# Kernel tuning notes

Measured on AMD Instinct MI355X. Metric: run time of the kernel, lower is better.

Reference implementation:

```python
"""Hybrid bidirectional encoder layer (Hymba-style parallel head groups).

One combined input projection feeds two token-mixer head groups that read the
same residual-stream input:
  A) grouped-query attention (8 query heads / 2 kv heads, head_dim 64) with
     per-head RMS-normalised q/k and 2-D axial rotary positions over a
     (ROWS x GRID_W) token grid, bidirectional, swept in 128-query blocks;
  B) bidirectional HGRN2 gated linear recurrence with state expansion
     (4 heads, 128x128 state per head), forget gate with learned per-layer
     lower bound, chunkwise form, forward + backward scans summed.
Each branch carries its own SiLU gate path (Mamba-style widening) from the
combined projection. Branch outputs are concatenated over head groups and
passed through one output projection. DeepNorm post-norm residual:
  x <- LayerNorm(alpha * x + sublayer(x)).

Inputs:  x (BATCH, SEQ, D_MODEL) float32 plus stacked per-layer weights.
Output:  (BATCH, SEQ, D_MODEL).
"""
import jax, jax.numpy as jnp
from jax import lax
import numpy as np

D_MODEL = 1024
BATCH = 8
SEQ = 4096
DEPTH = 1

GRID_W = 64
MIX_WIDTH = 1024
ATTN_WIDTH = 512
HEAD_DIM = 64
N_Q_HEADS = ATTN_WIDTH // HEAD_DIM
N_KV_HEADS = 2
KV_WIDTH = N_KV_HEADS * HEAD_DIM
AXIS_DIM = HEAD_DIM // 2
ROPE_THETA = 10000.0
Q_BLOCK = 128
HG_WIDTH = 512
HG_EXPAND = 128
HG_HEADS = HG_WIDTH // HG_EXPAND
HG_CHUNK = 64
RMS_EPS = 1e-6
LN_EPS = 1e-5
DEEPNORM_ALPHA = (2 * DEPTH) ** 0.25
DEEPNORM_BETA = (8 * DEPTH) ** -0.25
IN_SIZES = (ATTN_WIDTH, KV_WIDTH, KV_WIDTH, ATTN_WIDTH,
            HG_WIDTH, HG_WIDTH, HG_WIDTH, HG_WIDTH, HG_WIDTH)
IN_WIDTH = sum(IN_SIZES)


def rms_norm(x, w):
    xf = x.astype(jnp.float32)
    y = xf * lax.rsqrt(jnp.mean(xf * xf, axis=-1, keepdims=True) + RMS_EPS)
    return y * w.astype(jnp.float32)


def layer_norm(x, w, b):
    xf = x.astype(jnp.float32)
    mu = jnp.mean(xf, axis=-1, keepdims=True)
    xc = xf - mu
    var = jnp.mean(xc * xc, axis=-1, keepdims=True)
    return xc * lax.rsqrt(var + LN_EPS) * w.astype(jnp.float32) + b.astype(jnp.float32)


def axial_rope_tables(seq_len):
    rows = seq_len // GRID_W
    row = jnp.repeat(jnp.arange(rows, dtype=jnp.int32), GRID_W).astype(jnp.float32)
    col = jnp.tile(jnp.arange(GRID_W, dtype=jnp.int32), rows).astype(jnp.float32)
    inv = ROPE_THETA ** (-jnp.arange(0, AXIS_DIM, 2, dtype=jnp.float32) / AXIS_DIM)
    ang_r = row[:, None] * inv[None, :]
    ang_c = col[:, None] * inv[None, :]
    return jnp.cos(ang_r), jnp.sin(ang_r), jnp.cos(ang_c), jnp.sin(ang_c)


def _rotate(x, cos, sin):
    x1, x2 = jnp.split(x, 2, axis=-1)
    c = cos[:, None, :]
    s = sin[:, None, :]
    return jnp.concatenate([x1 * c - x2 * s, x2 * c + x1 * s], axis=-1)


def axial_rope(x, tabs):
    cos_r, sin_r, cos_c, sin_c = tabs
    x_row, x_col = jnp.split(x, 2, axis=-1)
    return jnp.concatenate([_rotate(x_row, cos_r, sin_r), _rotate(x_col, cos_c, sin_c)], axis=-1)


def block_attention(q, k, v):
    B, S = q.shape[0], q.shape[1]
    nb = S // Q_BLOCK
    G = N_Q_HEADS // N_KV_HEADS
    qb = q.reshape(B, nb, Q_BLOCK, N_KV_HEADS, G, HEAD_DIM).transpose(1, 0, 2, 3, 4, 5)
    scale = HEAD_DIM ** -0.5

    def one_block(qblk):
        s = jnp.einsum('bqhgd,bkhd->bhgqk', qblk, k).astype(jnp.float32) * scale
        p = jax.nn.softmax(s, axis=-1).astype(v.dtype)
        return jnp.einsum('bhgqk,bkhd->bqhgd', p, v)

    o = lax.map(one_block, qb)
    return o.transpose(1, 0, 2, 3, 4, 5).reshape(B, S, N_Q_HEADS * HEAD_DIM)


def hgrn2_chunk_scan(q, logf, i):
    B, T, H, K = q.shape
    V = i.shape[-1]
    N = T // HG_CHUNK
    q = q.reshape(B, N, HG_CHUNK, H, K)
    logf = logf.reshape(B, N, HG_CHUNK, H, K)
    i = i.reshape(B, N, HG_CHUNK, H, V)
    k = -jnp.expm1(logf)
    b = jnp.cumsum(logf, axis=2)
    b_last = b[:, :, -1:]
    b_mid = b[:, :, HG_CHUNK // 2:HG_CHUNK // 2 + 1]
    qm = q * jnp.exp(b - b_mid)
    km = k * jnp.exp(b_mid - b)
    A = jnp.einsum('bnthk,bnshk->bnhts', qm, km)
    tril = jnp.tril(jnp.ones((HG_CHUNK, HG_CHUNK), dtype=bool))
    A = jnp.where(tril, A, 0.0)
    o_intra = jnp.einsum('bnhts,bnshv->bnthv', A, i)
    U = jnp.einsum('bnshk,bnshv->bnhkv', k * jnp.exp(b_last - b), i)
    decay = jnp.exp(b_last[:, :, 0])

    def step(S, inp):
        d, u = inp
        return d[..., None] * S + u, S

    S0 = jnp.zeros((B, H, K, V), jnp.float32)
    _, S_prev = lax.scan(step, S0, (decay.swapaxes(0, 1), U.swapaxes(0, 1)))
    o_inter = jnp.einsum('bnthk,nbhkv->bnthv', q * jnp.exp(b), S_prev)
    return (o_intra + o_inter).reshape(B, T, H, V)


def hgrn2_bidirectional(q, i, z_fwd, z_bwd, lb):
    B, S = q.shape[0], q.shape[1]
    heads = lambda a: a.astype(jnp.float32).reshape(B, S, HG_HEADS, HG_EXPAND)
    qh = heads(jax.nn.silu(q.astype(jnp.float32))) * (HG_EXPAND ** -0.5)
    ih = heads(i)
    lbh = lb.reshape(2, HG_HEADS, HG_EXPAND)
    logf_f = jnp.log(lbh[0] + (1.0 - lbh[0]) * jax.nn.sigmoid(heads(z_fwd)))
    logf_b = jnp.log(lbh[1] + (1.0 - lbh[1]) * jax.nn.sigmoid(heads(z_bwd)))
    o_f = hgrn2_chunk_scan(qh, logf_f, ih)
    o_b = hgrn2_chunk_scan(qh[:, ::-1], logf_b[:, ::-1], ih[:, ::-1])[:, ::-1]
    return o_f + o_b


def setup_inputs(seed: int = 0) -> dict:
    key = jax.random.key(seed)
    ks = jax.random.split(key, 12)
    f32 = jnp.float32
    x = jax.random.normal(ks[0], (BATCH, SEQ, D_MODEL), f32)
    col_scale = jnp.concatenate([
        jnp.full((s,), DEEPNORM_BETA if idx in (2, 5) else 1.0, f32)
        for idx, s in enumerate(IN_SIZES)])
    w_in = jax.random.normal(ks[1], (DEPTH, D_MODEL, IN_WIDTH), f32) * (D_MODEL ** -0.5) * col_scale
    q_norm_w = 1.0 + 0.02 * jax.random.normal(ks[2], (DEPTH, HEAD_DIM), f32)
    k_norm_w = 1.0 + 0.02 * jax.random.normal(ks[3], (DEPTH, HEAD_DIM), f32)
    attn_norm_w = 1.0 + 0.02 * jax.random.normal(ks[4], (DEPTH, ATTN_WIDTH), f32)
    hg_lb_logits = 0.1 * jax.random.normal(ks[5], (2, DEPTH + 1, HG_WIDTH), f32)
    hg_norm_w = 1.0 + 0.02 * jax.random.normal(ks[6], (DEPTH, HG_EXPAND), f32)
    w_out = jax.random.normal(ks[7], (DEPTH, MIX_WIDTH, D_MODEL), f32) * (MIX_WIDTH ** -0.5) * DEEPNORM_BETA
    ln_w = 1.0 + 0.02 * jax.random.normal(ks[8], (DEPTH, D_MODEL), f32)
    ln_b = 0.02 * jax.random.normal(ks[9], (DEPTH, D_MODEL), f32)
    return {"x": x, "w_in": w_in, "q_norm_w": q_norm_w, "k_norm_w": k_norm_w,
            "attn_norm_w": attn_norm_w, "hg_lb_logits": hg_lb_logits, "hg_norm_w": hg_norm_w,
            "w_out": w_out, "ln_w": ln_w, "ln_b": ln_b}


def reference(x, w_in, q_norm_w, k_norm_w, attn_norm_w, hg_lb_logits, hg_norm_w, w_out, ln_w, ln_b):
    B, S = x.shape[0], x.shape[1]
    dt = x.dtype
    tabs = axial_rope_tables(S)
    lb_all = jnp.cumsum(jax.nn.softmax(hg_lb_logits.astype(jnp.float32), axis=1), axis=1)
    splits = [int(v) for v in np.cumsum(IN_SIZES)[:-1]]
    for l in range(DEPTH):
        proj = jnp.einsum('bsd,de->bse', x, w_in[l])
        aq, ak, av, ag, hq, hi, hff, hfb, hg = jnp.split(proj, splits, axis=-1)
        q = rms_norm(aq.reshape(B, S, N_Q_HEADS, HEAD_DIM), q_norm_w[l])
        k = rms_norm(ak.reshape(B, S, N_KV_HEADS, HEAD_DIM), k_norm_w[l])
        q = axial_rope(q, tabs).astype(dt)
        k = axial_rope(k, tabs).astype(dt)
        v = av.reshape(B, S, N_KV_HEADS, HEAD_DIM)
        attn = block_attention(q, k, v)
        attn_branch = rms_norm(attn, attn_norm_w[l]) * jax.nn.silu(ag.astype(jnp.float32))
        o = hgrn2_bidirectional(hq, hi, hff, hfb, lb_all[:, l, :])
        o = rms_norm(o, hg_norm_w[l]).reshape(B, S, HG_WIDTH)
        hg_branch = o * jax.nn.silu(hg.astype(jnp.float32))
        mix = jnp.concatenate([attn_branch, hg_branch], axis=-1).astype(dt)
        y = jnp.einsum('bse,ed->bsd', mix, w_out[l])
        x = layer_norm(DEEPNORM_ALPHA * x + y, ln_w[l], ln_b[l]).astype(dt)
    return x
```

## Files before the change

### kernel.hip

```cpp
#include <hip/hip_runtime.h>
#include <hip/hip_cooperative_groups.h>
#include <stdint.h>
#include <stdio.h>

namespace cg = cooperative_groups;

#ifndef ONE_LAUNCH
#define ONE_LAUNCH 1
#endif
#ifndef PROBE_P0
#define PROBE_P0 0
#endif
#ifndef PROBE_MIX
#define PROBE_MIX 0
#endif
#ifndef PROBE_P1
#define PROBE_P1 0
#endif
#ifndef PROBE_HG
#define PROBE_HG 0
#endif
#ifndef PROBE_AT
#define PROBE_AT 0
#endif
// ... 190 lines not shown
  GEMM_SUB(9, ra0, rb0, ra1, rb1)
  GEMM_SUB(10, ra1, rb1, ra2, rb2)
  GEMM_SUB(11, ra2, rb2, ra0, rb0)
  GEMM_SUB(12, ra0, rb0, ra1, rb1)
  GEMM_SUB(13, ra1, rb1, ra2, rb2)
  GEMM_SUB(14, ra2, rb2, ra0, rb0)
  GEMM_SUB(15, ra0, rb0, ra1, rb1)
#undef GEMM_SUB
#undef GEMM_COMPUTE
#undef GEMM_LOAD
#undef GEMM_STORE
}

struct XMap { int xcc, rank, nloc; };
__device__ __forceinline__ void p1_tile(const Params& p, char* smem, const int mt, const int nt) {
  const int lane = threadIdx.x & 63, w = threadIdx.x >> 6;
  const int wn = w & 1, wm = w >> 1;
  const int r0 = lane & 31, h0 = lane >> 5;
    f32x16 acc[2][2];
    {
      u32x4 ra0[4], rb0[4], ra1[4], rb1[4];
      gemm_issue(p.winT, p.xb, nt * 128, mt * 128, ra0, rb0, ra1, rb1);
      gemm_run(p.winT, p.xb, nt * 128, mt * 128, smem, acc, ra0, rb0, ra1, rb1);
    }
    {
    int r = r0, h = h0;
    asm volatile("" : "+v"(r), "+v"(h));
    u16* T = (u16*)smem;
    const int mbase = mt * 128 + wm * 64;
    if (nt <= 4) {
      const bool isq = nt < 4;
      const float* nw = isq ? p.q_norm_w : p.k_norm_w;
      const float sc = isq ? Q_PRESCALE : 1.0f;
#pragma unroll
      for (int b = 0; b < 2; ++b) {
        const int m = mbase + b * 32 + r;
        const int s = m & 4095;
        const int rp = s >> 6, cp = s & 63;
        float ss = 0.f;
#pragma unroll
        for (int a = 0; a < 2; ++a)
#pragma unroll
          for (int i = 0; i < 16; ++i) ss += acc[a][b][i] * acc[a][b][i];
        ss += __shfl_xor(ss, 32);
        const float rstd = rsqrtf(ss * (1.f / 64.f) + 1e-6f);
        u16* trow = T + (wm * 64 + b * 32 + r) * EP + wn * 64 + 4 * h;
#pragma unroll
        for (int a = 0; a < 2; ++a) {
          const int pos = a == 0 ? rp : cp;
          float y[16], o[16];
#pragma unroll
          for (int i = 0; i < 16; ++i) y[i] = acc[a][b][i] * rstd * nw[a * 32 + crow(i, h)];
#pragma unroll
          for (int i = 0; i < 8; ++i) {
            const float2 cs = p.rope[pos * 16 + crow(i, h)];
            o[i] = (y[i] * cs.x - y[i + 8] * cs.y) * sc;
            o[i + 8] = (y[i + 8] * cs.x + y[i] * cs.y) * sc;
          }
#pragma unroll
          for (int g = 0; g < 4; ++g) {
            u32x2 v; v.x = pack2(o[4 * g], o[4 * g + 1]); v.y = pack2(o[4 * g + 2], o[4 * g + 3]);
            *(u32x2*)(trow + a * 32 + 8 * g) = v;
          }
        }
      }
    } else if (nt == 5) {
#pragma unroll
      for (int b = 0; b < 2; ++b)
#pragma unroll
        for (int a = 0; a < 2; ++a)
#pragma unroll
          for (int i = 0; i < 16; ++i) T[(wn * 64 + a * 32 + crow(i, h)) * EP + wm * 64 + b * 32 + r] = f2bf(acc[a][b][i]);
    } else {
      const int gi = (nt - 6) >> 2;
      const int cb = ((nt - 6) & 3) * 128 + wn * 64;
#pragma unroll
      for (int b = 0; b < 2; ++b) {
        u16* trow = T + (wm * 64 + b * 32 + r) * EP + wn * 64 + 4 * h;
#pragma unroll
        for (int a = 0; a < 2; ++a)
#pragma unroll
          for (int g = 0; g < 4; ++g) {
            float v[4];
#pragma unroll
            for (int e = 0; e < 4; ++e) v[e] = acc[a][b][4 * g + e];
            u32x2 o;
            if (gi == 3 || gi == 4) {
              const float4 lb = *(const float4*)(p.lbv + (gi - 3) * 512 + cb + a * 32 + 8 * g + 4 * h);
              const float ox = __builtin_amdgcn_logf(lb.x + (1.f - lb.x) * __builtin_amdgcn_rcpf(1.f + __expf(-v[0])));
              const float oy = __builtin_amdgcn_logf(lb.y + (1.f - lb.y) * __builtin_amdgcn_rcpf(1.f + __expf(-v[1])));
              const float oz = __builtin_amdgcn_logf(lb.z + (1.f - lb.z) * __builtin_amdgcn_rcpf(1.f + __expf(-v[2])));
              const float ow = __builtin_amdgcn_logf(lb.w + (1.f - lb.w) * __builtin_amdgcn_rcpf(1.f + __expf(-v[3])));
              o.x = pack2h(ox, oy); o.y = pack2h(oz, ow);
            } else {
              if (gi == 0 || gi == 5) {
#pragma unroll
                for (int e = 0; e < 4; ++e) v[e] = silu_f(v[e]);
              } else if (gi == 1) {
#pragma unroll
                for (int e = 0; e < 4; ++e) v[e] = silu_f(v[e]) * HQ_SCALE;
              }
              o.x = pack2(v[0], v[1]); o.y = pack2(v[2], v[3]);
            }
            *(u32x2*)(trow + a * 32 + 8 * g) = o;
          }
      }
    }
    __syncthreads();
    {
      const int tid = threadIdx.x;
      const int ch = tid & 15, rw = tid >> 4;
      const int bi = (mt * 128) >> 12, s0 = (mt * 128) & 4095;
      u16* dbase; size_t rstride;
      if (nt < 4)       { dbase = p.q + ((size_t)(bi * 8 + nt * 2 + (ch >> 3)) * SEQ + s0) * 64 + (ch & 7) * 8; rstride = 64; }
      else if (nt == 4) { dbase = p.k + ((size_t)(bi * 2 + (ch >> 3)) * SEQ + s0) * 64 + (ch & 7) * 8; rstride = 64; }
      else if (nt == 5) { dbase = p.vT + (size_t)(bi * 2) * 64 * SEQ + s0 + ch * 8; rstride = SEQ; }
      else {
        const int gi = (nt - 6) >> 2;
        u16* gb = gi == 0 ? p.ga : gi == 1 ? p.hq : gi == 2 ? p.hi : gi == 3 ? p.lff : gi == 4 ? p.lfb : p.gh;
        dbase = gb + (size_t)(mt * 128) * 512 + ((nt - 6) & 3) * 128 + ch * 8; rstride = 512;
      }
#pragma unroll
      for (int j = 0; j < 8; ++j) {
        const int row = j * 16 + rw;
        const u32x4 v = *(const u32x4*)(T + row * EP + ch * 8);
        *(u32x4*)(dbase + (size_t)row * rstride) = v;
      }
    }
    }
}

__device__ void phase1(const Params& p, char* smem, int bid, int nblk, const XMap xm) {
  const int ntiles = xm.xcc >= 0 ? 704 : (MTOK / 128) * 22;
  const int tstep = xm.xcc >= 0 ? xm.nloc : nblk;
  for (int tile = xm.xcc >= 0 ? xm.rank : bid; tile < ntiles; tile += tstep) {
    int mt, j;
    if (xm.xcc >= 0) {
      int ml;
      if (tile < 512) { const int g = tile >> 8, rem = tile & 255, c = rem >> 6, q = rem & 63; ml = c * 8 + (q >> 3); j = g * 8 + (q & 7); }
      else { const int t2 = tile - 512, c = t2 / 48, q = t2 % 48; ml = c * 8 + q / 6; j = 16 + q % 6; }
      mt = xm.xcc * 32 + ml;
    } else { mt = tile / 22; j = tile % 22; }
    const int nt = j < 6 ? j : j + 4;
    p1_tile(p, smem, mt, nt);
  }
}

constexpr int AP = 72;
constexpr int ATT_LDS = 2 * 2 * 64 * AP * 2;
DI float fast_exp2(float x) { return __builtin_amdgcn_exp2f(x); }

__device__ void attn_item(const Params& p, char* smem, int item) {
  const int tid = threadIdx.x, lane = tid & 63, w = __builtin_amdgcn_readfirstlane(tid >> 6), r = lane & 31, h = lane >> 5;
  const int qb = item & 31, head = (item >> 5) & 7, bi = item >> 8;
  const int kvh = head >> 2;
  const int q0 = qb * 128 + w * 32;
  u16* sm = (u16*)smem;
  bf16x8 qf[4];
  {
    const u16* qp = p.q + ((size_t)(bi * 8 + head) * SEQ + q0 + r) * 64 + h * 8;
#pragma unroll
    for (int ks = 0; ks < 4; ++ks) qf[ks] = *(const bf16x8*)(qp + ks * 16);
  }
  const int lc = tid & 7, lr = tid >> 3;
  const u16* kg = p.k + (size_t)(bi * 2 + kvh) * SEQ * 64 + (size_t)lr * 64 + lc * 8;
  const u16* vg = p.vT + (size_t)(bi * 2 + kvh) * 64 * SEQ + (size_t)lr * SEQ + lc * 8;
  const int kw = lr * AP + lc * 8;
  const int vw = lr * AP + (lc >> 1) * 16 + (lc & 1) * 4;
  u32x4 rkA[2], rvA[2], rkB[2], rvB[2];
#define ATT_LOADK(RK, T) _Pragma("unroll") for (int j = 0; j < 2; ++j) RK[j] = *(const u32x4*)(kg + (size_t)((T) * 64 + j * 32) * 64);
#define ATT_LOADV(RV, T) _Pragma("unroll") for (int j = 0; j < 2; ++j) RV[j] = *(const u32x4*)(vg + (size_t)j * 32 * SEQ + (T) * 64);
#define ATT_STOREK(RK, S) _Pragma("unroll") for (int j = 0; j < 2; ++j) *(u32x4*)(sm + (S) * 64 * AP + kw + j * 32 * AP) = RK[j];
#define ATT_STOREV(RV, S) _Pragma("unroll") for (int j = 0; j < 2; ++j) { u16* vd = sm + (2 + (S)) * 64 * AP + vw + j * 32 * AP; *(u32x2*)(vd) = RV[j].xy; *(u32x2*)(vd + 8) = RV[j].zw; }
#define ATT_QK(DST, S)                                                                      \
  _Pragma("unroll") for (int kt2 = 0; kt2 < 2; ++kt2) {                                     \
    _Pragma("unroll") for (int i = 0; i < 16; ++i) DST[kt2][i] = MINIT;                     \
    _Pragma("unroll") for (int ks = 0; ks < 4; ++ks) {                                      \
      const bf16x8 kf = *(const bf16x8*)(sm + (S) * 64 * AP + (kt2 * 32 + r) * AP + ks * 16 + h * 8); \
      DST[kt2] = MFMA32(kf, qf[ks], DST[kt2]);                                              \
    }                                                                                       \
  }
  ATT_LOADK(rkA, 0) ATT_LOADV(rvA, 0)
  ATT_LOADK(rkB, 1)
  __syncthreads();
  ATT_STOREK(rkA, 0) ATT_STOREV(rvA, 0)
  ATT_STOREK(rkB, 1)
  ATT_LOADK(rkA, 2) ATT_LOADV(rvA, 1)
  __syncthreads();
  f32x16 o[2];
#pragma unroll
  for (int dt = 0; dt < 2; ++dt)
#pragma unroll
    for (int i = 0; i < 16; ++i) o[dt][i] = 0.f;
  float mrun = 0.f, lsum = 0.f;
  f32x16 sa[2], sb[2];
  { const float MINIT = 0.f; ATT_QK(sa, 0) }
  __syncthreads();
#define ATT_STEP(CUR, NXT, T, RKW, RVW, RKL, RVL)                                           \
  {                                                                                         \
    const int t_ = (T);                                                                     \
    if (t_ + 3 < 64) { ATT_LOADK(RKL, t_ + 3) }     \
    if (t_ + 2 < 64) { ATT_LOADV(RVL, t_ + 2) }                                             \
    const float mref_ = mrun;                    \
    float mx = CUR[0][0];                                                                   \
    _Pragma("unroll") for (int i = 1; i < 16; ++i) mx = fmaxf(mx, CUR[0][i]);               \
    _Pragma("unroll") for (int i = 0; i < 16; ++i) mx = fmaxf(mx, CUR[1][i]);               \
    mx = fmaxf(mx, __shfl_xor(mx, 32));                                                     \
    float shift = 0.f;                                                                      \
    if (t_ == 0 || __any(mx > 0.f)) {     \
      shift = t_ == 0 ? mx : fmaxf(mx, 0.f);                                                \
      const float al = fast_exp2(-shift);                                                   \
      lsum *= al;                                                                           \
      _Pragma("unroll") for (int dt = 0; dt < 2; ++dt)                                      \
        _Pragma("unroll") for (int i = 0; i < 16; ++i) o[dt][i] *= al;                      \
      mrun = mref_ + shift;                                                                 \
      _Pragma("unroll") for (int kt2 = 0; kt2 < 2; ++kt2)                                   \
        _Pragma("unroll") for (int i = 0; i < 16; ++i) CUR[kt2][i] -= shift;                \
    }                                                                                       \
    if (t_ + 1 < 64) { const float MINIT = -mrun; ATT_QK(NXT, (t_ + 1) & 1) }               \
    _Pragma("unroll") for (int kt2 = 0; kt2 < 2; ++kt2)                                     \
      _Pragma("unroll") for (int i = 0; i < 16; ++i) { const float e = fast_exp2(CUR[kt2][i]); CUR[kt2][i] = e; lsum += e; } \
    _Pragma("unroll") for (int s2 = 0; s2 < 4; ++s2) {                                      \
      u32x4 pk;                                                                             \
      pk.x = pack2(CUR[s2 >> 1][8 * (s2 & 1) + 0], CUR[s2 >> 1][8 * (s2 & 1) + 1]);         \
      pk.y = pack2(CUR[s2 >> 1][8 * (s2 & 1) + 2], CUR[s2 >> 1][8 * (s2 & 1) + 3]);         \
      pk.z = pack2(CUR[s2 >> 1][8 * (s2 & 1) + 4], CUR[s2 >> 1][8 * (s2 & 1) + 5]);         \
      pk.w = pack2(CUR[s2 >> 1][8 * (s2 & 1) + 6], CUR[s2 >> 1][8 * (s2 & 1) + 7]);         \
      const bf16x8 pf = __builtin_bit_cast(bf16x8, pk);                                     \
      _Pragma("unroll") for (int dt = 0; dt < 2; ++dt) {                                    \
        const bf16x8 vf = *(const bf16x8*)(sm + (2 + (t_ & 1)) * 64 * AP + (dt * 32 + r) * AP + s2 * 16 + h * 8); \
        o[dt] = MFMA32(vf, pf, o[dt]);                                                      \
      }                                                                                     \
    }                                                                                       \
    if (t_ + 2 < 64) { ATT_STOREK(RKW, t_ & 1) }                                            \
    if (t_ + 1 < 64) { ATT_STOREV(RVW, (t_ + 1) & 1) }                                      \
    __syncthreads();                                                                        \
  }
  for (int t = 0; t < 64; t += 2) {
    ATT_STEP(sa, sb, t, rkA, rvA, rkB, rvB)
    ATT_STEP(sb, sa, t + 1, rkB, rvB, rkA, rvA)
  }
#undef ATT_STEP
#undef ATT_QK
#undef ATT_LOADK
#undef ATT_LOADV
#undef ATT_STOREK
#undef ATT_STOREV
  lsum += __shfl_xor(lsum, 32);
  const float il = 1.f / lsum;
  u16* op = p.attn + ((size_t)bi * SEQ + q0 + r) * 512 + head * 64 + 4 * h;
#pragma unroll
  for (int dt = 0; dt < 2; ++dt)
#pragma unroll
    for (int g = 0; g < 4; ++g) {
      u32x2 v; v.x = pack2(o[dt][4 * g] * il, o[dt][4 * g + 1] * il); v.y = pack2(o[dt][4 * g + 2] * il, o[dt][4 * g + 3] * il);
      *(u32x2*)(op + dt * 32 + 8 * g) = v;
    }
}

constexpr int HQP = 136;
constexpr int HSP = 72;
constexpr int H_QM = 0;
constexpr int H_KM = H_QM + 64 * HQP * 2;
constexpr int H_KUT = H_KM + 64 * HQP * 2;
constexpr int H_IT = H_KUT + 128 * HSP * 2;
constexpr int H_F32 = H_IT + 128 * HSP * 2;
constexpr int HG_LDS = H_F32 + 7 * 128 * 4;

__device__ void hgrn_item(const Params& p, char* smem, int item) {
  const int tid = threadIdx.x, lane = tid & 63, w = __builtin_amdgcn_readfirstlane(tid >> 6), r = lane & 31, h = lane >> 5;
  const int dir = item & 1, hh = (item >> 1) & 3, bi = item >> 3;
  u16* QM = (u16*)(smem + H_QM);
  u16* KM = (u16*)(smem + H_KM);
  u16* AM = (u16*)(smem + H_KM);
  u16* KUT = (u16*)(smem + H_KUT);
  u16* IT = (u16*)(smem + H_IT);
  float* tot = (float*)(smem + H_F32);
  float* first2 = tot + 512;
  float* emid = tot + 640;
  float* dec = tot + 768;
  const u16* lf = dir ? p.lfb : p.lff;
  u16* og = dir ? p.ob : p.of;
  const int kp = lane;
  const int k16 = (2 * kp) & 15, grp = k16 >> 2;
  const int pk0 = ((2 * kp) & ~15) | ((grp == 1 ? 2 : grp == 2 ? 1 : grp) << 2) | ((2 * kp) & 3);
  const int tp = tid & 31, vc = (tid >> 5) * 16;
  f32x16 S[4];
#pragma unroll
  for (int a = 0; a < 4; ++a)
#pragma unroll
    for (int i = 0; i < 16; ++i) S[a][i] = 0.f;
  const size_t colb = (size_t)hh * 128;
  const unsigned olane = (unsigned)((dir ? 4 - 4 * h : 4 * h) * 1024 + (hh * 128 + w * 32 + r) * 2);
  uint32_t lgv[16], qv[16];
#define HG_LOAD(C)                                                                                   \
  {                                                                                                  \
    const int s0_ = dir ? SEQ - 64 * ((C) + 1) : 64 * (C);                                           \
    const size_t tb_ = (size_t)bi * SEQ + s0_;                                                       \
    _Pragma("unroll") for (int e = 0; e < 16; ++e) {                                                 \
      const int tau = 16 * w + e;                                                                    \
      const size_t tok = tb_ + (dir ? 63 - tau : tau);                                               \
      lgv[e] = *(const uint32_t*)((const char*)(lf + tok * 512 + colb) + (unsigned)(kp * 4));        \
      qv[e] = *(const uint32_t*)((const char*)(p.hq + tok * 512 + colb) + (unsigned)(kp * 4));       \
    }                                                                                                \
  }
  HG_LOAD(0)
  __syncthreads();
  for (int c0 = 0; c0 < 64 * (1 + PROBE_HG); ++c0) {
    const int c = c0 & 63;
#if PROBE_HG
    if (c0 == 64) {
#pragma unroll
      for (int a = 0; a < 4; ++a)
#pragma unroll
        for (int i = 0; i < 16; ++i) S[a][i] = 0.f;
    }
#endif
    const int s0 = dir ? SEQ - 64 * (c + 1) : 64 * c;
    const size_t tb = (size_t)bi * SEQ + s0;
    const size_t tok0 = tb + (dir ? 63 - 2 * tp : 2 * tp), tok1 = tb + (dir ? 62 - 2 * tp : 2 * tp + 1);
    const u32x4 ia0 = *(const u32x4*)(p.hi + tok0 * 512 + colb + vc), ia1 = *(const u32x4*)(p.hi + tok0 * 512 + colb + vc + 8);
    const u32x4 ib0 = *(const u32x4*)(p.hi + tok1 * 512 + colb + vc), ib1 = *(const u32x4*)(p.hi + tok1 * 512 + colb + vc + 8);
    {
      float2 run = make_float2(0.f, 0.f);
#pragma unroll
      for (int e = 0; e < 16; ++e) { run.x += h2f_lo(lgv[e]); run.y += h2f_hi(lgv[e]); }
      *(float2*)(tot + w * 128 + 2 * kp) = run;
      if (w == 2) *(float2*)(first2 + 2 * kp) = make_float2(h2f_lo(lgv[0]), h2f_hi(lgv[0]));
    }
    __syncthreads();
    {
      const float2 t0 = *(const float2*)(tot + 2 * kp), t1 = *(const float2*)(tot + 128 + 2 * kp);
      const float2 t2 = *(const float2*)(tot + 256 + 2 * kp), t3 = *(const float2*)(tot + 384 + 2 * kp);
      const float2 f2 = *(const float2*)(first2 + 2 * kp);
      float2 pre = make_float2(0.f, 0.f);
      if (w > 0) { pre.x += t0.x; pre.y += t0.y; }
      if (w > 1) { pre.x += t1.x; pre.y += t1.y; }
      if (w > 2) { pre.x += t2.x; pre.y += t2.y; }
      const float2 bmid = make_float2(t0.x + t1.x + f2.x, t0.y + t1.y + f2.y);
      const float2 blast = make_float2(t0.x + t1.x + t2.x + t3.x, t0.y + t1.y + t2.y + t3.y);
      const float ccx = fast_exp2(blast.x - bmid.x), ccy = fast_exp2(blast.y - bmid.y);
      uint32_t kux[8], kuy[8];
      float pkx = 0.f, pky = 0.f;
      float2 run = make_float2(pre.x - bmid.x, pre.y - bmid.y);
#pragma unroll
      for (int e = 0; e < 16; ++e) {
        const float lgx = h2f_lo(lgv[e]), lgy = h2f_hi(lgv[e]);
        run.x += lgx; run.y += lgy;
        const float rx = run.x, ry = run.y;
        const float e1x = fast_exp2(rx), e1y = fast_exp2(ry), e2x = fast_exp2(-rx), e2y = fast_exp2(-ry);
        const float gx = 1.f - fast_exp2(lgx), gy = 1.f - fast_exp2(lgy);
        const float qx = __uint_as_float(qv[e] << 16), qy = __uint_as_float(qv[e] & 0xffff0000u);
        const float kmx = gx * e2x, kmy = gy * e2y;
        const int t = 16 * w + e;
        *(uint32_t*)(QM + t * HQP + pk0) = pack2(qx * e1x, qy * e1y);
        *(uint32_t*)(KM + t * HQP + pk0) = pack2(kmx, kmy);
        if (e & 1) { kux[e >> 1] = pack2(pkx, kmx * ccx); kuy[e >> 1] = pack2(pky, kmy * ccy); }
        else { pkx = kmx * ccx; pky = kmy * ccy; }
      }
      u32x4* d0 = (u32x4*)(KUT + (2 * kp) * HSP + 16 * w);
      u32x4* d1 = (u32x4*)(KUT + (2 * kp + 1) * HSP + 16 * w);
      u32x4 v;
      v.x = kux[0]; v.y = kux[1]; v.z = kux[2]; v.w = kux[3]; d0[0] = v;
      v.x = kux[4]; v.y = kux[5]; v.z = kux[6]; v.w = kux[7]; d0[1] = v;
      v.x = kuy[0]; v.y = kuy[1]; v.z = kuy[2]; v.w = kuy[3]; d1[0] = v;
      v.x = kuy[4]; v.y = kuy[5]; v.z = kuy[6]; v.w = kuy[7]; d1[1] = v;
      if (w == 0) {
        *(float2*)(emid + 2 * kp) = make_float2(fast_exp2(bmid.x), fast_exp2(bmid.y));
        *(float2*)(dec + 2 * kp) = make_float2(fast_exp2(blast.x), fast_exp2(blast.y));
      }
    }
    {
      uint32_t* d = (uint32_t*)(IT + vc * HSP + 2 * tp);
#pragma unroll
      for (int j = 0; j < 4; ++j) {
        d[(2 * j) * (HSP / 2)] = (ia0[j] & 0xffffu) | (ib0[j] << 16);
        d[(2 * j + 1) * (HSP / 2)] = (ia0[j] >> 16) | (ib0[j] & 0xffff0000u);
        d[(8 + 2 * j) * (HSP / 2)] = (ia1[j] & 0xffffu) | (ib1[j] << 16);
        d[(8 + 2 * j + 1) * (HSP / 2)] = (ia1[j] >> 16) | (ib1[j] & 0xffff0000u);
      }
    }
    __syncthreads();
    if (c0 + 1 < 64 * (1 + PROBE_HG)) HG_LOAD((c + 1) & 63)
    {
      const int ti = w >> 1, si = w & 1;
      f32x16 d;
#pragma unroll
      for (int i = 0; i < 16; ++i) d[i] = 0.f;
      if (w != 1) {
#pragma unroll
        for (int ks = 0; ks < 8; ++ks) {
          const bf16x8 af = *(const bf16x8*)(KM + (si * 32 + r) * HQP + ks * 16 + h * 8);
          const bf16x8 bf = *(const bf16x8*)(QM + (ti * 32 + r) * HQP + ks * 16 + h * 8);
          d = MFMA32(af, bf, d);
        }
      }
      __syncthreads();
      const int t = ti * 32 + r;
#pragma unroll
      for (int g = 0; g < 4; ++g) {
        const int sb = si * 32 + 8 * g + 4 * h;
        u32x2 v;
        v.x = pack2(sb + 0 <= t ? d[4 * g + 0] : 0.f, sb + 1 <= t ? d[4 * g + 1] : 0.f);
        v.y = pack2(sb + 2 <= t ? d[4 * g + 2] : 0.f, sb + 3 <= t ? d[4 * g + 3] : 0.f);
        *(u32x2*)(AM + t * HSP + sb) = v;
      }
    }
    __syncthreads();
    {
      f32x16 oa0, oa1;
// ... 236 lines not shown
        }
      }
    }
    }
  }
}

__device__ void phase4(const Params& p, int bid, int nblk) {
  const int lane = threadIdx.x & 63, w = threadIdx.x >> 6;
  const int stride = nblk * 4;
  for (int m0 = bid * 4 + w; m0 < MTOK; m0 += 4 * stride) {
    float4 v[4][4];
#pragma unroll
    for (int u = 0; u < 4; ++u) {
      const int m = m0 + u * stride;
      if (m < MTOK) {
        const float4* row = (const float4*)(p.z + (size_t)m * 1024);
#pragma unroll
        for (int j = 0; j < 4; ++j) v[u][j] = row[lane + 64 * j];
      }
    }
#pragma unroll
    for (int u = 0; u < 4; ++u) {
      const int m = m0 + u * stride;
      if (m < MTOK) {
        float4* row = (float4*)(p.out + (size_t)m * 1024);
        float s = 0.f;
#pragma unroll
        for (int j = 0; j < 4; ++j) s += v[u][j].x + v[u][j].y + v[u][j].z + v[u][j].w;
#pragma unroll
        for (int o = 32; o >= 1; o >>= 1) s += __shfl_xor(s, o);
        const float mu = s * (1.f / 1024.f);
        float q = 0.f;
#pragma unroll
        for (int j = 0; j < 4; ++j) {
          v[u][j].x -= mu; v[u][j].y -= mu; v[u][j].z -= mu; v[u][j].w -= mu;
          q += v[u][j].x * v[u][j].x + v[u][j].y * v[u][j].y + v[u][j].z * v[u][j].z + v[u][j].w * v[u][j].w;
        }
#pragma unroll
        for (int o = 32; o >= 1; o >>= 1) q += __shfl_xor(q, o);
        const float rstd = rsqrtf(q * (1.f / 1024.f) + 1e-5f);
#pragma unroll
        for (int j = 0; j < 4; ++j) {
          const float4 wv = ((const float4*)p.ln_w)[lane + 64 * j], bv = ((const float4*)p.ln_b)[lane + 64 * j];
          float4 o;
          o.x = v[u][j].x * rstd * wv.x + bv.x; o.y = v[u][j].y * rstd * wv.y + bv.y;
          o.z = v[u][j].z * rstd * wv.z + bv.z; o.w = v[u][j].w * rstd * wv.w + bv.w;
          row[lane + 64 * j] = o;
        }
      }
    }
  }
}


#define XB_TMO      128
#define XB_XCNT(j)  (256  + 64 * (j))
#define XB_XSUB(j)  (1280 + 64 * (j))
#define XB_XGEN(j)  (2304 + 64 * (j))
#define XB_TOP      3328
#define XB_TOPGEN   3392
#define XCD_BAR_WORDS 3456
#define XB_SPIN_CAP (1u << 18)
#define LAS __attribute__((address_space(3)))
DI unsigned xb_ld(unsigned* p) { return __hip_atomic_load(p, __ATOMIC_RELAXED, __HIP_MEMORY_SCOPE_AGENT); }
DI unsigned xb_add(unsigned* p, unsigned v) { return __hip_atomic_fetch_add(p, v, __ATOMIC_RELAXED, __HIP_MEMORY_SCOPE_AGENT); }
DI unsigned xb_xcc_id() { return (unsigned)__builtin_amdgcn_s_getreg((3 << 11) | 20) & 0xFu; }
#define XB_SPIN(cond, bar) do { unsigned _sp = 0; while (cond) { __builtin_amdgcn_s_sleep(1); \
    if ((++_sp & 255u) == 0u) { if (xb_ld(&(bar)[XB_TMO])) break; if (_sp > XB_SPIN_CAP) { atomicAdd(&(bar)[XB_TMO], 1u); break; } } } } while (0)
struct XcdBarrier { unsigned* bar; unsigned x; volatile LAS unsigned* st; };
DI XcdBarrier xcd_barrier_post(unsigned* bar, volatile LAS unsigned* st, unsigned& rank) {
  XcdBarrier b; b.bar = bar; b.x = xb_xcc_id(); b.st = st;
  rank = 0u;
  if (threadIdx.x == 0) rank = xb_add(&bar[XB_XCNT(b.x)], 1u);
  return b;
}
DI void xcd_barrier_complete(unsigned* bar, unsigned x, unsigned& nloc, unsigned& nx) {
  const unsigned G = gridDim.x * gridDim.y * gridDim.z;
  unsigned sum, cnt, mine, sp = 0u;
  for (;;) {
    sum = 0u; cnt = 0u; mine = 0u;
#pragma unroll
    for (unsigned j = 0; j < 16; ++j) { const unsigned c = xb_ld(&bar[XB_XCNT(j)]); sum += c; cnt += (c > 0u) ? 1u : 0u; mine = (j == x) ? c : mine; }
    if (sum == G) break;
    __builtin_amdgcn_s_sleep(1);
    if ((++sp & 255u) == 0u) { if (xb_ld(&bar[XB_TMO])) break; if (sp > XB_SPIN_CAP) { atomicAdd(&bar[XB_TMO], 1u); break; } }
  }
  nloc = mine > 0u ? mine : 1u; nx = cnt > 0u ? cnt : 1u;
}
DI void xcd_barrier(const XcdBarrier& b) {
  asm volatile("s_waitcnt vmcnt(0)" ::: "memory");
  __syncthreads();
  if (threadIdx.x == 0) {
    unsigned* bar = b.bar;
    __builtin_amdgcn_s_waitcnt(0);
    unsigned nloc = b.st[0], nx = b.st[1];
    if (nloc == 0u) { xcd_barrier_complete(bar, b.x, nloc, nx); b.st[0] = nloc; b.st[1] = nx; }
    const unsigned old = xb_add(&bar[XB_XSUB(b.x)], 1u);
    const unsigned gen = old / nloc;
    if (old + 1u == (gen + 1u) * nloc) {
      __builtin_amdgcn_fence(__ATOMIC_RELEASE, "agent");
      asm volatile("s_waitcnt vmcnt(0)" ::: "memory");
      const unsigned og = xb_add(&bar[XB_TOP], 1u);
      const unsigned tg = og / nx;
      if (og + 1u == (tg + 1u) * nx) xb_add(&bar[XB_TOPGEN], 1u);
      else XB_SPIN(xb_ld(&bar[XB_TOPGEN]) == tg, bar);
      __builtin_amdgcn_fence(__ATOMIC_ACQUIRE, "agent");
      xb_add(&bar[XB_XGEN(b.x)], 1u);
      asm volatile("s_waitcnt vmcnt(0)" ::: "memory");
    } else {
      XB_SPIN(xb_ld(&bar[XB_XGEN(b.x)]) == gen, bar);
      __builtin_amdgcn_fence(__ATOMIC_ACQUIRE, "agent");
      asm volatile("s_waitcnt vmcnt(0)" ::: "memory");
    }
  }
  __syncthreads();
}

constexpr int MEGA_LDS = HG_LDS > GEMM_LDS ? HG_LDS : GEMM_LDS;
__global__ void __launch_bounds__(256, 2) mega_kernel(Params p) {
  __shared__ __attribute__((aligned(16))) char smem[MEGA_LDS];
  __shared__ uint4 xb_words;
  __shared__ int s_item;
  __shared__ int s_xm[4];
  cg::grid_group grid = cg::this_grid();
  const int bid = blockIdx.x, nblk = gridDim.x;
  if (threadIdx.x == 0) xb_words = make_uint4(0u, 0u, 0u, 0u);
  __syncthreads();
  unsigned my_rank;
  XcdBarrier xb = xcd_barrier_post(p.bar, (volatile LAS unsigned*)&xb_words, my_rank);
  if (p.out == nullptr) grid.sync();
  phase0(p, smem, bid, nblk);
#if PROBE_P0
  phase0(p, smem, bid, nblk);
#endif
  xcd_barrier(xb);
  if (threadIdx.x == 0) {
    unsigned sum = 0;
#pragma unroll
    for (int j = 0; j < 8; ++j) sum += xb_ld(&p.bar[XB_XCNT(j)]);
    const bool ok = sum == (unsigned)nblk && xb.x < 8u && xb_words.y == 8u;
    s_xm[0] = ok ? (int)xb.x : -1; s_xm[1] = (int)my_rank; s_xm[2] = (int)xb_words.x;
  }
  __syncthreads();
  XMap xm; xm.xcc = s_xm[0]; xm.rank = s_xm[1]; xm.nloc = s_xm[2];
  phase1(p, smem, bid, nblk, xm);
  xcd_barrier(xb);
  for (int it = bid; it < 64; it += nblk) hgrn_item(p, smem, it);
  for (;;) {
    __syncthreads();
    if (threadIdx.x == 0) s_item = atomicAdd(p.ctr, 1);
    __syncthreads();
    const int it = __builtin_amdgcn_readfirstlane(s_item);
    if (it >= 4096) break;
    if (it < 2048) attn_item(p, smem, it);
    else { const int g = it - 2048, jj = g & 7; p1_tile(p, smem, g >> 3, jj < 4 ? 6 + jj : 22 + jj); }
  }
  xcd_barrier(xb);
  phase_mix(p, bid, nblk);
#if PROBE_MIX
  phase_mix(p, bid, nblk);
#endif
  xcd_barrier(xb);
  phase3(p, smem, bid, nblk, xm);
  xcd_barrier(xb);
  phase4(p, bid, nblk);
}

__global__ __launch_bounds__(256) void k_phase0(Params p) { __shared__ __attribute__((aligned(16))) char smem[64 * 65 * 4]; phase0(p, smem, blockIdx.x, gridDim.x); }
__global__ __launch_bounds__(256) void k_phase1(Params p) { __shared__ __attribute__((aligned(16))) char smem[GEMM_LDS]; XMap xm; xm.xcc = -1; xm.rank = 0; xm.nloc = 1; phase1(p, smem, blockIdx.x, gridDim.x, xm); }
__global__ __launch_bounds__(256) void k_attn(Params p) { __shared__ __attribute__((aligned(16))) char smem[GEMM_LDS]; for (int it = blockIdx.x; it < 4096; it += gridDim.x) { if (it < 2048) attn_item(p, smem, it); else { const int g = it - 2048, jj = g & 7; p1_tile(p, smem, g >> 3, jj < 4 ? 6 + jj : 22 + jj); } } }
__global__ __launch_bounds__(256) void k_hgrn(Params p) { __shared__ __attribute__((aligned(16))) char smem[HG_LDS]; for (int it = blockIdx.x; it < 64; it += gridDim.x) hgrn_item(p, smem, it); }
__global__ __launch_bounds__(256) void k_mix(Params p) { phase_mix(p, blockIdx.x, gridDim.x); }
__global__ __launch_bounds__(256) void k_phase3(Params p) { __shared__ __attribute__((aligned(16))) char smem[GEMM_LDS]; XMap xm; xm.xcc = -1; xm.rank = 0; xm.nloc = 1; phase3(p, smem, blockIdx.x, gridDim.x, xm); }
__global__ __launch_bounds__(256) void k_phase4(Params p) { phase4(p, blockIdx.x, gridDim.x); }

extern "C" void kernel_launch(void* const* d_in, const int* in_sizes, int n_in, void* d_out, int out_size, void* d_ws, size_t ws_size,
                              hipStream_t stream) {
  Params p{};
  p.x = (const float*)d_in[0]; p.w_in = (const float*)d_in[1]; p.q_norm_w = (const float*)d_in[2]; p.k_norm_w = (const float*)d_in[3];
  p.attn_norm_w = (const float*)d_in[4]; p.lb_logits = (const float*)d_in[5]; p.hg_norm_w = (const float*)d_in[6];
  p.w_out = (const float*)d_in[7]; p.ln_w = (const float*)d_in[8]; p.ln_b = (const float*)d_in[9];
  p.out = (float*)d_out;
  char* ws = (char*)d_ws;
  size_t off = 0;
  auto take = [&](size_t bytes) { char* r = ws + off; off += (bytes + 255) & ~(size_t)255; return r; };
  p.xb = (u16*)take((size_t)MTOK * 1024 * 2);
  p.winT = (u16*)take((size_t)INW * 1024 * 2);
  p.woutT = (u16*)take((size_t)1024 * 1024 * 2);
  p.rope = (float2*)take(1024 * 8);
  p.lbv = (float*)take(1024 * 4);
  p.q = (u16*)take((size_t)MTOK * 512 * 2);
  p.k = (u16*)take((size_t)MTOK * 128 * 2);
  p.vT = (u16*)take((size_t)MTOK * 128 * 2);
  p.ga = (u16*)take((size_t)MTOK * 512 * 2);
  p.hq = (u16*)take((size_t)MTOK * 512 * 2);
  p.hi = (u16*)take((size_t)MTOK * 512 * 2);
  p.lff = (u16*)take((size_t)MTOK * 512 * 4);
  p.lfb = (u16*)take((size_t)MTOK * 512 * 4);
  p.gh = (u16*)take((size_t)MTOK * 512 * 2);
  p.attn = (u16*)take((size_t)MTOK * 512 * 2);
  p.of = (u16*)take((size_t)MTOK * 512 * 2);
  p.ob = (u16*)take((size_t)MTOK * 512 * 2);
  p.ctr = (int*)take(256);
  p.bar = (unsigned*)take(XCD_BAR_WORDS * 4);
  p.mix = p.hq;
  p.z = (float*)p.lff;
  if (off > ws_size) { fprintf(stderr, "workspace too small: need %zu have %zu\n", off, ws_size); return; }
#if ONE_LAUNCH
  static int grid_blocks = 0;
  if (!grid_blocks) {
    int dev = 0, cus = 0, per_cu = 0;
    hipGetDevice(&dev);
    hipDeviceGetAttribute(&cus, hipDeviceAttributeMultiprocessorCount, dev);
    hipOccupancyMaxActiveBlocksPerMultiprocessor(&per_cu, mega_kernel, 256, 0);
    if (per_cu > 2) per_cu = 2;
    grid_blocks = cus * per_cu;
    if (grid_blocks < 64) fprintf(stderr, "grid too small: %d\n", grid_blocks);
  }
  hipMemsetAsync(p.ctr, 0, 256 + ((XCD_BAR_WORDS * 4 + 255) & ~255), stream);
  void* args[] = {&p};
  hipError_t e = hipLaunchCooperativeKernel((void*)mega_kernel, dim3(grid_blocks), dim3(256), args, 0, stream);
  if (e != hipSuccess) fprintf(stderr, "cooperative launch failed: %s (grid %d)\n", hipGetErrorString(e), grid_blocks);
#else
  k_phase0<<<1024, 256, 0, stream>>>(p);
  k_phase1<<<512, 256, 0, stream>>>(p);
  k_attn<<<2048, 256, 0, stream>>>(p);
  k_hgrn<<<64, 256, 0, stream>>>(p);
  k_mix<<<2048, 256, 0, stream>>>(p);
  k_phase3<<<512, 256, 0, stream>>>(p);
  k_phase4<<<2048, 256, 0, stream>>>(p);
#endif
}
```

Baseline: 1.086 ms.

## Process two query heads sharing a KV head per attention work item

```diff
diff --git a/kernel.hip b/kernel.hip
--- a/kernel.hip
+++ b/kernel.hip
@@ -366,110 +366,132 @@
 
 __device__ void attn_item(const Params& p, char* smem, int item) {
   const int tid = threadIdx.x, lane = tid & 63, w = __builtin_amdgcn_readfirstlane(tid >> 6), r = lane & 31, h = lane >> 5;
-  const int qb = item & 31, head = (item >> 5) & 7, bi = item >> 8;
-  const int kvh = head >> 2;
+  const int qb = item & 31, pair = (item >> 5) & 3, bi = item >> 7;
+  const int kvh = pair >> 1;
   const int q0 = qb * 128 + w * 32;
   u16* sm = (u16*)smem;
-  bf16x8 qf[4];
-  {
-    const u16* qp = p.q + ((size_t)(bi * 8 + head) * SEQ + q0 + r) * 64 + h * 8;
-#pragma unroll
-    for (int ks = 0; ks < 4; ++ks) qf[ks] = *(const bf16x8*)(qp + ks * 16);
+  bf16x8 qf[2][4];
+#pragma unroll
+  for (int hd = 0; hd < 2; ++hd) {
+    const u16* qp = p.q + ((size_t)(bi * 8 + pair * 2 + hd) * SEQ + q0 + r) * 64 + h * 8;
+#pragma unroll
+    for (int ks = 0; ks < 4; ++ks) qf[hd][ks] = *(const bf16x8*)(qp + ks * 16);
   }
   const int lc = tid & 7, lr = tid >> 3;
   const u16* kg = p.k + (size_t)(bi * 2 + kvh) * SEQ * 64 + (size_t)lr * 64 + lc * 8;
   const u16* vg = p.vT + (size_t)(bi * 2 + kvh) * 64 * SEQ + (size_t)lr * SEQ + lc * 8;
   const int kw = lr * AP + lc * 8;
   const int vw = lr * AP + (lc >> 1) * 16 + (lc & 1) * 4;
-  u32x4 rkA[2], rvA[2], rkB[2], rvB[2];
-#define ATT_LOADK(RK, T) _Pragma("unroll") for (int j = 0; j < 2; ++j) RK[j] = *(const u32x4*)(kg + (size_t)((T) * 64 + j * 32) * 64);
-#define ATT_LOADV(RV, T) _Pragma("unroll") for (int j = 0; j < 2; ++j) RV[j] = *(const u32x4*)(vg + (size_t)j * 32 * SEQ + (T) * 64);
-#define ATT_STOREK(RK, S) _Pragma("unroll") for (int j = 0; j < 2; ++j) *(u32x4*)(sm + (S) * 64 * AP + kw + j * 32 * AP) = RK[j];
-#define ATT_STOREV(RV, S) _Pragma("unroll") for (int j = 0; j < 2; ++j) { u16* vd = sm + (2 + (S)) * 64 * AP + vw + j * 32 * AP; *(u32x2*)(vd) = RV[j].xy; *(u32x2*)(vd + 8) = RV[j].zw; }
-#define ATT_QK(DST, S)                                                                      \
-  _Pragma("unroll") for (int kt2 = 0; kt2 < 2; ++kt2) {                                     \
-    _Pragma("unroll") for (int i = 0; i < 16; ++i) DST[kt2][i] = MINIT;                     \
-    _Pragma("unroll") for (int ks = 0; ks < 4; ++ks) {                                      \
-      const bf16x8 kf = *(const bf16x8*)(sm + (S) * 64 * AP + (kt2 * 32 + r) * AP + ks * 16 + h * 8); \
-      DST[kt2] = MFMA32(kf, qf[ks], DST[kt2]);                                              \
-    }                                                                                       \
-  }
-  ATT_LOADK(rkA, 0) ATT_LOADV(rvA, 0)
-  ATT_LOADK(rkB, 1)
+  u32x4 rk[2], rv[2];
+#pragma unroll
+  for (int j = 0; j < 2; ++j) { rk[j] = *(const u32x4*)(kg + (size_t)j * 32 * 64); rv[j] = *(const u32x4*)(vg + (size_t)j * 32 * SEQ); }
   __syncthreads();
-  ATT_STOREK(rkA, 0) ATT_STOREV(rvA, 0)
-  ATT_STOREK(rkB, 1)
-  ATT_LOADK(rkA, 2) ATT_LOADV(rvA, 1)
+#pragma unroll
+  for (int j = 0; j < 2; ++j) {
+    *(u32x4*)(sm + kw + j * 32 * AP) = rk[j];
+    u16* vd = sm + 64 * AP + vw + j * 32 * AP;
+    *(u32x2*)(vd) = rv[j].xy; *(u32x2*)(vd + 8) = rv[j].zw;
+  }
   __syncthreads();
-  f32x16 o[2];
-#pragma unroll
-  for (int dt = 0; dt < 2; ++dt)
-#pragma unroll
-    for (int i = 0; i < 16; ++i) o[dt][i] = 0.f;
-  float mrun = 0.f, lsum = 0.f;
-  f32x16 sa[2], sb[2];
-  { const float MINIT = 0.f; ATT_QK(sa, 0) }
-  __syncthreads();
-#define ATT_STEP(CUR, NXT, T, RKW, RVW, RKL, RVL)                                           \
-  {                                                                                         \
-    const int t_ = (T);                                                                     \
-    if (t_ + 3 < 64) { ATT_LOADK(RKL, t_ + 3) }     \
-    if (t_ + 2 < 64) { ATT_LOADV(RVL, t_ + 2) }                                             \
-    const float mref_ = mrun;                    \
-    float mx = CUR[0][0];                                                                   \
-    _Pragma("unroll") for (int i = 1; i < 16; ++i) mx = fmaxf(mx, CUR[0][i]);               \
-    _Pragma("unroll") for (int i = 0; i < 16; ++i) mx = fmaxf(mx, CUR[1][i]);               \
-    mx = fmaxf(mx, __shfl_xor(mx, 32));                                                     \
-    float shift = 0.f;                                                                      \
-    if (t_ == 0 || __any(mx > 0.f)) {     \
-      shift = t_ == 0 ? mx : fmaxf(mx, 0.f);                                                \
-      const float al = fast_exp2(-shift);                                                   \
-      lsum *= al;                                                                           \
-      _Pragma("unroll") for (int dt = 0; dt < 2; ++dt)                                      \
-        _Pragma("unroll") for (int i = 0; i < 16; ++i) o[dt][i] *= al;                      \
-      mrun = mref_ + shift;                                                                 \
-      _Pragma("unroll") for (int kt2 = 0; kt2 < 2; ++kt2)                                   \
-        _Pragma("unroll") for (int i = 0; i < 16; ++i) CUR[kt2][i] -= shift;                \
-    }                                                                                       \
-    if (t_ + 1 < 64) { const float MINIT = -mrun; ATT_QK(NXT, (t_ + 1) & 1) }               \
-    _Pragma("unroll") for (int kt2 = 0; kt2 < 2; ++kt2)                                     \
-      _Pragma("unroll") for (int i = 0; i < 16; ++i) { const float e = fast_exp2(CUR[kt2][i]); CUR[kt2][i] = e; lsum += e; } \
-    _Pragma("unroll") for (int s2 = 0; s2 < 4; ++s2) {                                      \
-      u32x4 pk;                                                                             \
-      pk.x = pack2(CUR[s2 >> 1][8 * (s2 & 1) + 0], CUR[s2 >> 1][8 * (s2 & 1) + 1]);         \
-      pk.y = pack2(CUR[s2 >> 1][8 * (s2 & 1) + 2], CUR[s2 >> 1][8 * (s2 & 1) + 3]);         \
-      pk.z = pack2(CUR[s2 >> 1][8 * (s2 & 1) + 4], CUR[s2 >> 1][8 * (s2 & 1) + 5]);         \
-      pk.w = pack2(CUR[s2 >> 1][8 * (s2 & 1) + 6], CUR[s2 >> 1][8 * (s2 & 1) + 7]);         \
-      const bf16x8 pf = __builtin_bit_cast(bf16x8, pk);                                     \
-      _Pragma("unroll") for (int dt = 0; dt < 2; ++dt) {                                    \
-        const bf16x8 vf = *(const bf16x8*)(sm + (2 + (t_ & 1)) * 64 * AP + (dt * 32 + r) * AP + s2 * 16 + h * 8); \
-        o[dt] = MFMA32(vf, pf, o[dt]);                                                      \
-      }                                                                                     \
-    }                                                                                       \
-    if (t_ + 2 < 64) { ATT_STOREK(RKW, t_ & 1) }                                            \
-    if (t_ + 1 < 64) { ATT_STOREV(RVW, (t_ + 1) & 1) }                                      \
-    __syncthreads();                                                                        \
-  }
-  for (int t = 0; t < 64; t += 2) {
-    ATT_STEP(sa, sb, t, rkA, rvA, rkB, rvB)
-    ATT_STEP(sb, sa, t + 1, rkB, rvB, rkA, rvA)
-  }
-#undef ATT_STEP
-#undef ATT_QK
-#undef ATT_LOADK
-#undef ATT_LOADV
-#undef ATT_STOREK
-#undef ATT_STOREV
-  lsum += __shfl_xor(lsum, 32);
-  const float il = 1.f / lsum;
-  u16* op = p.attn + ((size_t)bi * SEQ + q0 + r) * 512 + head * 64 + 4 * h;
-#pragma unroll
-  for (int dt = 0; dt < 2; ++dt)
-#pragma unroll
-    for (int g = 0; g < 4; ++g) {
-      u32x2 v; v.x = pack2(o[dt][4 * g] * il, o[dt][4 * g + 1] * il); v.y = pack2(o[dt][4 * g + 2] * il, o[dt][4 * g + 3] * il);
-      *(u32x2*)(op + dt * 32 + 8 * g) = v;
-    }
+  f32x16 o[2][2];
+#pragma unroll
+  for (int hd = 0; hd < 2; ++hd)
+#pragma unroll
+    for (int dt = 0; dt < 2; ++dt)
+#pragma unroll
+      for (int i = 0; i < 16; ++i) o[hd][dt][i] = 0.f;
+  float mrun[2] = {-INFINITY, -INFINITY}, lsum[2] = {0.f, 0.f};
+  for (int t = 0; t < 64; ++t) {
+    const int st = t & 1;
+    if (t + 1 < 64) {
+#pragma unroll
+      for (int j = 0; j < 2; ++j) {
+        rk[j] = *(const u32x4*)(kg + (size_t)((t + 1) * 64 + j * 32) * 64);
+        rv[j] = *(const u32x4*)(vg + (size_t)j * 32 * SEQ + (t + 1) * 64);
+      }
+    }
+    const u16* sK = sm + (st * 2 + 0) * 64 * AP;
+    const u16* sV = sm + (st * 2 + 1) * 64 * AP;
+    f32x16 sc[2][2];
+#pragma unroll
+    for (int kt2 = 0; kt2 < 2; ++kt2) {
+#pragma unroll
+      for (int hd = 0; hd < 2; ++hd)
+#pragma unroll
+        for (int i = 0; i < 16; ++i) sc[hd][kt2][i] = 0.f;
+#pragma unroll
+      for (int ks = 0; ks < 4; ++ks) {
+        const bf16x8 kf = *(const bf16x8*)(sK + (kt2 * 32 + r) * AP + ks * 16 + h * 8);
+        sc[0][kt2] = MFMA32(kf, qf[0][ks], sc[0][kt2]);
+        sc[1][kt2] = MFMA32(kf, qf[1][ks], sc[1][kt2]);
+      }
+    }
+#pragma unroll
+    for (int hd = 0; hd < 2; ++hd) {
+      float mx = sc[hd][0][0];
+#pragma unroll
+      for (int i = 1; i < 16; ++i) mx = fmaxf(mx, sc[hd][0][i]);
+#pragma unroll
+      for (int i = 0; i < 16; ++i) mx = fmaxf(mx, sc[hd][1][i]);
+      mx = fmaxf(mx, __shfl_xor(mx, 32));
+      if (__any(mx > mrun[hd])) {
+        const float mn = fmaxf(mrun[hd], mx);
+        const float al = fast_exp2(mrun[hd] - mn);
+        lsum[hd] *= al;
+#pragma unroll
+        for (int dt = 0; dt < 2; ++dt)
+#pragma unroll
+          for (int i = 0; i < 16; ++i) o[hd][dt][i] *= al;
+        mrun[hd] = mn;
+      }
+#pragma unroll
+      for (int kt2 = 0; kt2 < 2; ++kt2)
+#pragma unroll
+        for (int i = 0; i < 16; ++i) { const float e = fast_exp2(sc[hd][kt2][i] - mrun[hd]); sc[hd][kt2][i] = e; lsum[hd] += e; }
+    }
+#pragma unroll
+    for (int s2 = 0; s2 < 4; ++s2) {
+      bf16x8 pf[2];
+#pragma unroll
+      for (int hd = 0; hd < 2; ++hd) {
+        u32x4 pk;
+        pk.x = pack2(sc[hd][s2 >> 1][8 * (s2 & 1) + 0], sc[hd][s2 >> 1][8 * (s2 & 1) + 1]);
+        pk.y = pack2(sc[hd][s2 >> 1][8 * (s2 & 1) + 2], sc[hd][s2 >> 1][8 * (s2 & 1) + 3]);
+        pk.z = pack2(sc[hd][s2 >> 1][8 * (s2 & 1) + 4], sc[hd][s2 >> 1][8 * (s2 & 1) + 5]);
+        pk.w = pack2(sc[hd][s2 >> 1][8 * (s2 & 1) + 6], sc[hd][s2 >> 1][8 * (s2 & 1) + 7]);
+        pf[hd] = __builtin_bit_cast(bf16x8, pk);
+      }
+#pragma unroll
+      for (int dt = 0; dt < 2; ++dt) {
+        const bf16x8 vf = *(const bf16x8*)(sV + (dt * 32 + r) * AP + s2 * 16 + h * 8);
+        o[0][dt] = MFMA32(vf, pf[0], o[0][dt]);
+        o[1][dt] = MFMA32(vf, pf[1], o[1][dt]);
+      }
+    }
+    if (t + 1 < 64) {
+      const int ns = st ^ 1;
+#pragma unroll
+      for (int j = 0; j < 2; ++j) {
+        *(u32x4*)(sm + (ns * 2 + 0) * 64 * AP + kw + j * 32 * AP) = rk[j];
+        u16* vd = sm + (ns * 2 + 1) * 64 * AP + vw + j * 32 * AP;
+        *(u32x2*)(vd) = rv[j].xy; *(u32x2*)(vd + 8) = rv[j].zw;
+      }
+    }
+    __syncthreads();
+  }
+#pragma unroll
+  for (int hd = 0; hd < 2; ++hd) {
+    const float l = lsum[hd] + __shfl_xor(lsum[hd], 32);
+    const float il = 1.f / l;
+    u16* op = p.attn + ((size_t)bi * SEQ + q0 + r) * 512 + (pair * 2 + hd) * 64 + 4 * h;
+#pragma unroll
+    for (int dt = 0; dt < 2; ++dt)
+#pragma unroll
+      for (int g = 0; g < 4; ++g) {
+        u32x2 v; v.x = pack2(o[hd][dt][4 * g] * il, o[hd][dt][4 * g + 1] * il); v.y = pack2(o[hd][dt][4 * g + 2] * il, o[hd][dt][4 * g + 3] * il);
+        *(u32x2*)(op + dt * 32 + 8 * g) = v;
+      }
+  }
 }
 
 constexpr int HQP = 136;
@@ -1012,9 +1034,9 @@
     if (threadIdx.x == 0) s_item = atomicAdd(p.ctr, 1);
     __syncthreads();
     const int it = __builtin_amdgcn_readfirstlane(s_item);
-    if (it >= 4096) break;
-    if (it < 2048) attn_item(p, smem, it);
-    else { const int g = it - 2048, jj = g & 7; p1_tile(p, smem, g >> 3, jj < 4 ? 6 + jj : 22 + jj); }
+    if (it >= 1024 + 2048) break;
+    if (it < 1024) attn_item(p, smem, it);
+    else { const int g = it - 1024, jj = g & 7; p1_tile(p, smem, g >> 3, jj < 4 ? 6 + jj : 22 + jj); }
   }
   xcd_barrier(xb);
   phase_mix(p, bid, nblk);
@@ -1029,7 +1051,7 @@
 
 __global__ __launch_bounds__(256) void k_phase0(Params p) { __shared__ __attribute__((aligned(16))) char smem[64 * 65 * 4]; phase0(p, smem, blockIdx.x, gridDim.x); }
 __global__ __launch_bounds__(256) void k_phase1(Params p) { __shared__ __attribute__((aligned(16))) char smem[GEMM_LDS]; XMap xm; xm.xcc = -1; xm.rank = 0; xm.nloc = 1; phase1(p, smem, blockIdx.x, gridDim.x, xm); }
-__global__ __launch_bounds__(256) void k_attn(Params p) { __shared__ __attribute__((aligned(16))) char smem[GEMM_LDS]; for (int it = blockIdx.x; it < 4096; it += gridDim.x) { if (it < 2048) attn_item(p, smem, it); else { const int g = it - 2048, jj = g & 7; p1_tile(p, smem, g >> 3, jj < 4 ? 6 + jj : 22 + jj); } } }
+__global__ __launch_bounds__(256) void k_attn(Params p) { __shared__ __attribute__((aligned(16))) char smem[GEMM_LDS]; for (int it = blockIdx.x; it < 3072; it += gridDim.x) { if (it < 1024) attn_item(p, smem, it); else { const int g = it - 1024, jj = g & 7; p1_tile(p, smem, g >> 3, jj < 4 ? 6 + jj : 22 + jj); } } }
 __global__ __launch_bounds__(256) void k_hgrn(Params p) { __shared__ __attribute__((aligned(16))) char smem[HG_LDS]; for (int it = blockIdx.x; it < 64; it += gridDim.x) hgrn_item(p, smem, it); }
 __global__ __launch_bounds__(256) void k_mix(Params p) { phase_mix(p, blockIdx.x, gridDim.x); }
 __global__ __launch_bounds__(256) void k_phase3(Params p) { __shared__ __attribute__((aligned(16))) char smem[GEMM_LDS]; XMap xm; xm.xcc = -1; xm.rank = 0; xm.nloc = 1; phase3(p, smem, blockIdx.x, gridDim.x, xm); }
```

After: 1.056 ms. 1.03x faster.
